# Performance work log

Hardware: AMD Instinct MI355X
Metric: run time of the kernel (lower is better)

The kernel has to match this reference:

```python
import math
import jax, jax.numpy as jnp
from jax import lax
import numpy as np

D_MODEL = 1024
BATCH = 8
SEQ = 8192
DEPTH = 2

PLE_DIM = 256
D_FF = 2816
DA_QK_DIM = 64
DA_V_DIM = 2 * DA_QK_DIM
DA_HEADS = (D_MODEL // 2) // DA_V_DIM
DA_WIDTH = DA_HEADS * DA_V_DIM
SSM_GROUP = 16
SSM_WIDTH = D_MODEL // 4
SSM_GROUPS = SSM_WIDTH // SSM_GROUP
SSM_STATE = 64
SA_HEAD_DIM = 64
SA_WIDTH = D_MODEL // 4
SA_HEADS = SA_WIDTH // SA_HEAD_DIM
IDX_HEADS = 8
IDX_DIM = 32
TOPK_MAX = 256
REL_BUCKETS = 32
REL_MAX_DIST = 128
N_ATT_HEADS = DA_HEADS + SA_HEADS
Q_BLOCK = 128
D_MIX = DA_WIDTH + SSM_WIDTH + SA_WIDTH
ALPHA = (2 * DEPTH) ** 0.25
BETA = (8 * DEPTH) ** -0.25
LN_EPS = 1e-5
IN_SIZES = (DA_HEADS * 2 * DA_QK_DIM, DA_HEADS * 2 * DA_QK_DIM, DA_HEADS * DA_V_DIM,
            SSM_WIDTH,
            SA_HEADS * SA_HEAD_DIM, SA_HEAD_DIM, SA_HEAD_DIM,
            IDX_HEADS * IDX_DIM, IDX_DIM, IDX_HEADS)
IN_COLS = sum(IN_SIZES)


def layer_norm(x, g, b):
    xf = x.astype(jnp.float32)
    mu = xf.mean(-1, keepdims=True)
    var = jnp.square(xf - mu).mean(-1, keepdims=True)
    return ((xf - mu) * lax.rsqrt(var + LN_EPS) * g + b).astype(x.dtype)


def rms_norm(x, g):
    xf = x.astype(jnp.float32)
    return (xf * lax.rsqrt(jnp.mean(xf * xf, -1, keepdims=True) + LN_EPS) * g).astype(x.dtype)


def swiglu(x, w_gate, w_up, w_down):
    return (jax.nn.silu(x @ w_gate) * (x @ w_up)) @ w_down


def t5_bucket(rel):
    n = jnp.maximum(rel, 0)
    max_exact = REL_BUCKETS // 2
    nf = jnp.maximum(n, 1).astype(jnp.float32)
    large = max_exact + (jnp.log(nf / max_exact) / math.log(REL_MAX_DIST / max_exact)
                         * (REL_BUCKETS - max_exact)).astype(jnp.int32)
    large = jnp.minimum(large, REL_BUCKETS - 1)
    return jnp.where(n < max_exact, n, large)


def diff_attention(q, k, v, lam, bias_table):
    bsz, L, H = q.shape[0], q.shape[1], q.shape[2]
    nb = L // Q_BLOCK
    scale = DA_QK_DIM ** -0.5
    key_pos = jnp.arange(L)
    q_blocks = q.reshape(bsz, nb, Q_BLOCK, H, 2, DA_QK_DIM).swapaxes(0, 1)

    def block(args):
        qb, start = args
        qpos = start + jnp.arange(Q_BLOCK)
        rel = qpos[:, None] - key_pos[None, :]
        bias = bias_table[t5_bucket(rel)].transpose(2, 0, 1).astype(jnp.float32)
        s = jnp.einsum('bqhcd,bshcd->bhcqs', qb, k).astype(jnp.float32) * scale + bias[None, :, None]
        s = jnp.where(rel >= 0, s, -jnp.inf)
        pr = jax.nn.softmax(s, axis=-1)
        a = (pr[:, :, 0] - lam * pr[:, :, 1]).astype(v.dtype)
        return jnp.einsum('bhqs,bshe->bqhe', a, v)

    o = lax.map(block, (q_blocks, jnp.arange(nb) * Q_BLOCK))
    return o.swapaxes(0, 1).reshape(bsz, L, H, DA_V_DIM)


def _ssm_combine(e1, e2):
    a1r, a1i, b1r, b1i = e1
    a2r, a2i, b2r, b2i = e2
    return (a2r * a1r - a2i * a1i, a2r * a1i + a2i * a1r,
            a2r * b1r - a2i * b1i + b2r, a2r * b1i + a2i * b1r + b2i)


def s5_ssm(u, lam_re, lam_im, log_dt, b_re, b_im, c_re, c_im, d_skip, w_glu):
    f32 = jnp.float32
    bsz, L, _ = u.shape
    ug = u.reshape(bsz, L, SSM_GROUPS, SSM_GROUP).astype(f32)
    dt = jnp.exp(log_dt.astype(f32))[:, None]
    lr, li = lam_re.astype(f32), lam_im.astype(f32)
    mag = jnp.exp(lr * dt)
    ab_re, ab_im = mag * jnp.cos(li * dt), mag * jnp.sin(li * dt)
    den = lr * lr + li * li
    nr, ni = ab_re - 1.0, ab_im
    f_re, f_im = (nr * lr + ni * li) / den, (ni * lr - nr * li) / den
    br, bi = b_re.astype(f32), b_im.astype(f32)
    bb_re = f_re[..., None] * br - f_im[..., None] * bi
    bb_im = f_re[..., None] * bi + f_im[..., None] * br
    bu_re = jnp.einsum('gpc,blgc->blgp', bb_re, ug)
    bu_im = jnp.einsum('gpc,blgc->blgp', bb_im, ug)
    a_re = jnp.broadcast_to(ab_re, bu_re.shape)
    a_im = jnp.broadcast_to(ab_im, bu_re.shape)
    _, _, x_re, x_im = lax.associative_scan(_ssm_combine, (a_re, a_im, bu_re, bu_im), axis=1)
    y = (jnp.einsum('gcp,blgp->blgc', c_re.astype(f32), x_re)
         - jnp.einsum('gcp,blgp->blgc', c_im.astype(f32), x_im))
    y = y + d_skip.astype(f32).reshape(SSM_GROUPS, SSM_GROUP) * ug
    y = jax.nn.gelu(y.reshape(bsz, L, SSM_WIDTH))
    y = y * jax.nn.sigmoid(y @ w_glu.astype(f32))
    return y.astype(u.dtype)


def dsa_attention(q, k, v, qi, ki, wi, bias_table):
    bsz, L = q.shape[0], q.shape[1]
    topk = min(TOPK_MAX, L // 4)
    nb = L // Q_BLOCK
    key_pos = jnp.arange(L)
    scale = SA_HEAD_DIM ** -0.5
    w_scale = IDX_HEADS ** -0.5 * IDX_DIM ** -0.5

    def to_blocks(a):
        return a.reshape(bsz, nb, Q_BLOCK, *a.shape[2:]).swapaxes(0, 1)

    def block(args):
        qb, qib, wib, start = args
        qpos = start + jnp.arange(Q_BLOCK)
        iscore = jax.nn.relu(jnp.einsum('bqhd,bsd->bqhs', qib, ki).astype(jnp.float32))
        iscore = jnp.einsum('bqhs,bqh->bqs', iscore, wib.astype(jnp.float32) * w_scale)
        iscore = jnp.where(key_pos[None, :] <= qpos[:, None], iscore, -jnp.inf)
        _, idx = lax.top_k(iscore, topk)
        k_sel = jax.vmap(lambda kk, ii: kk[ii])(k, idx)
        v_sel = jax.vmap(lambda vv, ii: vv[ii])(v, idx)
        rel = qpos[None, :, None] - idx
        bias = bias_table[t5_bucket(rel)].transpose(0, 3, 1, 2).astype(jnp.float32)
        s = jnp.einsum('bqhd,bqkd->bhqk', qb, k_sel).astype(jnp.float32) * scale + bias
        s = jnp.where((rel >= 0)[:, None], s, -jnp.inf)
        pr = jax.nn.softmax(s, axis=-1).astype(v.dtype)
        return jnp.einsum('bhqk,bqkd->bqhd', pr, v_sel)

    o = lax.map(block, (to_blocks(q), to_blocks(qi), to_blocks(wi), jnp.arange(nb) * Q_BLOCK))
    return o.swapaxes(0, 1).reshape(bsz, L, SA_WIDTH)


def hybrid_mixer(x, w_in, w_o, lam_q1, lam_k1, lam_q2, lam_k2, lam_init, subln_g,
                 ssm_lam_re, ssm_lam_im, ssm_log_dt, ssm_b_re, ssm_b_im, ssm_c_re, ssm_c_im,
                 ssm_d, ssm_w_glu, rel_bias):
    bsz, L, _ = x.shape
    h = x @ w_in
    offsets = [int(o) for o in np.cumsum(IN_SIZES)[:-1]]
    da_q, da_k, da_v, ssm_u, sa_q, sa_k, sa_v, ix_q, ix_k, ix_w = jnp.split(h, offsets, axis=-1)
    lam = (jnp.exp(jnp.sum(lam_q1.astype(jnp.float32) * lam_k1))
           - jnp.exp(jnp.sum(lam_q2.astype(jnp.float32) * lam_k2)) + lam_init)
    o_da = diff_attention(da_q.reshape(bsz, L, DA_HEADS, 2, DA_QK_DIM),
                          da_k.reshape(bsz, L, DA_HEADS, 2, DA_QK_DIM),
                          da_v.reshape(bsz, L, DA_HEADS, DA_V_DIM),
                          lam, rel_bias[:, :DA_HEADS])
    o_da = (rms_norm(o_da, subln_g) * (1.0 - lam_init)).reshape(bsz, L, DA_WIDTH)
    o_ssm = s5_ssm(ssm_u, ssm_lam_re, ssm_lam_im, ssm_log_dt, ssm_b_re, ssm_b_im,
                   ssm_c_re, ssm_c_im, ssm_d, ssm_w_glu)
    o_sa = dsa_attention(sa_q.reshape(bsz, L, SA_HEADS, SA_HEAD_DIM), sa_k, sa_v,
                         ix_q.reshape(bsz, L, IDX_HEADS, IDX_DIM), ix_k, ix_w,
                         rel_bias[:, DA_HEADS:])
    return jnp.concatenate([o_da, o_ssm, o_sa], axis=-1) @ w_o


def setup_inputs(seed: int = 0) -> dict:
    key = jax.random.key(seed)
    ks = iter(jax.random.split(key, 40))
    f32 = jnp.float32

    def nrm(shape, scale):
        return jax.random.normal(next(ks), shape, f32) * scale

    def gain(shape):
        return 1.0 + nrm(shape, 0.02)

    N = DEPTH
    n_idx = jnp.arange(SSM_STATE, dtype=f32)
    log_dt = jax.random.uniform(next(ks), (N, SSM_GROUPS), f32, math.log(1e-3), math.log(1e-1))
    return {
        'x': nrm((BATCH, SEQ, D_MODEL), 1.0),
        'p': nrm((DEPTH, BATCH, SEQ, PLE_DIM), 1.0),
        'rel_bias': nrm((REL_BUCKETS, N_ATT_HEADS), 0.5),
        'ffn1_w_gate': nrm((N, D_MODEL, D_FF), D_MODEL ** -0.5),
        'ffn1_w_up': nrm((N, D_MODEL, D_FF), D_MODEL ** -0.5),
        'ffn1_w_down': nrm((N, D_FF, D_MODEL), D_FF ** -0.5 * BETA),
        'ln1_g': gain((N, D_MODEL)),
        'ln1_b': nrm((N, D_MODEL), 0.02),
        'w_in': nrm((N, D_MODEL, IN_COLS), D_MODEL ** -0.5),
        'w_o': nrm((N, D_MIX, D_MODEL), D_MIX ** -0.5 * BETA),
        'da_lam_q1': nrm((N, DA_QK_DIM), 0.1),
        'da_lam_k1': nrm((N, DA_QK_DIM), 0.1),
        'da_lam_q2': nrm((N, DA_QK_DIM), 0.1),
        'da_lam_k2': nrm((N, DA_QK_DIM), 0.1),
        'da_subln_g': gain((N, DA_V_DIM)),
        'ssm_lam_re': -0.5 + nrm((N, SSM_GROUPS, SSM_STATE), 0.01),
        'ssm_lam_im': jnp.pi * n_idx + nrm((N, SSM_GROUPS, SSM_STATE), 0.01),
        'ssm_log_dt': log_dt,
        'ssm_b_re': nrm((N, SSM_GROUPS, SSM_STATE, SSM_GROUP), (2.0 * SSM_GROUP) ** -0.5),
        'ssm_b_im': nrm((N, SSM_GROUPS, SSM_STATE, SSM_GROUP), (2.0 * SSM_GROUP) ** -0.5),
        'ssm_c_re': nrm((N, SSM_GROUPS, SSM_GROUP, SSM_STATE), SSM_STATE ** -0.5),
        'ssm_c_im': nrm((N, SSM_GROUPS, SSM_GROUP, SSM_STATE), SSM_STATE ** -0.5),
        'ssm_d': nrm((N, SSM_WIDTH), 1.0),
        'ssm_w_glu': nrm((N, SSM_WIDTH, SSM_WIDTH), SSM_WIDTH ** -0.5),
        'ln2_g': gain((N, D_MODEL)),
        'ln2_b': nrm((N, D_MODEL), 0.02),
# ... rest of the reference not shown
```

## Files before the change

### kernel.hip

```cpp
#include <hip/hip_runtime.h>
#include <hip/hip_cooperative_groups.h>
#include <stdint.h>
#include <math.h>
#include <stdio.h>
#include <string.h>
namespace cg = cooperative_groups;

#ifndef MULTI_LAUNCH
#define MULTI_LAUNCH 0
#endif

typedef unsigned short u16;
typedef __attribute__((ext_vector_type(8))) short bf16x8;
typedef __attribute__((ext_vector_type(4))) short s16x4;
typedef __attribute__((ext_vector_type(16))) float f32x16;
typedef __attribute__((ext_vector_type(4))) unsigned u32x4;
typedef __attribute__((ext_vector_type(2))) unsigned u32x2;

#define DI __device__ __forceinline__
#define MFMA32(a, b, c) __builtin_amdgcn_mfma_f32_32x32x16_bf16((a), (b), (c), 0, 0, 0)

constexpr int T_ = 65536;
constexpr int L_ = 8192;
constexpr int D_ = 1024;
constexpr int FF_ = 2816;
constexpr float ALPHA_ = 1.41421356237309515f;
constexpr float LN_EPS_ = 1e-5f;
constexpr float LOG2E_ = 1.44269504088896341f;
constexpr int LDS_BYTES = 73728;

constexpr size_t SZ_WGU = (size_t)5632 * 1024 * 2;
constexpr size_t SZ_WD = (size_t)1024 * 2816 * 2;
constexpr size_t SZ_WIN = (size_t)2560 * 1024 * 2;
constexpr size_t SZ_WO = (size_t)1024 * 1024 * 2;
constexpr size_t SZ_WGLU = (size_t)256 * 256 * 2;
constexpr size_t SZ_WPG = (size_t)1024 * 1024 * 2;
constexpr size_t SZ_WPP = (size_t)1024 * 256 * 2;
constexpr size_t OFF_WGU1 = 0;
constexpr size_t OFF_WD1 = OFF_WGU1 + 2 * SZ_WGU;
constexpr size_t OFF_WGU2 = OFF_WD1 + 2 * SZ_WD;
constexpr size_t OFF_WD2 = OFF_WGU2 + 2 * SZ_WGU;
constexpr size_t OFF_WIN = OFF_WD2 + 2 * SZ_WD;
constexpr size_t OFF_WO = OFF_WIN + 2 * SZ_WIN;
constexpr size_t OFF_WGLU = OFF_WO + 2 * SZ_WO;
constexpr size_t OFF_WPG = OFF_WGLU + 2 * SZ_WGLU;
constexpr size_t OFF_WPP = OFF_WPG + 2 * SZ_WPG;
constexpr size_t OFF_COEFA = OFF_WPP + 2 * SZ_WPP;
constexpr size_t OFF_COEFB = OFF_COEFA + 2 * 16 * 64 * 16;
constexpr size_t OFF_LAM = OFF_COEFB + 2 * 16 * 64 * 16 * 8;
constexpr size_t OFF_BIAS = OFF_LAM + 256;
constexpr size_t OFF_XB = OFF_BIAS + 8 * 129 * 4 + 32;
constexpr size_t OFF_PB = OFF_XB + (size_t)T_ * 1024 * 2;
constexpr size_t OFF_H = OFF_PB + (size_t)2 * T_ * 256 * 2;
constexpr size_t SZ_H = (size_t)384 << 20;
constexpr size_t OFF_CC = OFF_H + SZ_H;
constexpr size_t OFF_CANDK = OFF_CC + (size_t)T_ * 1024 * 2;
constexpr int CAP_ = 2048;
constexpr size_t OFF_CANDI = OFF_CANDK + (size_t)512 * 32 * CAP_ * 4;
constexpr size_t WS_END = OFF_CANDI + (size_t)512 * 32 * CAP_ * 2;
constexpr size_t MB_ = (size_t)1 << 20;
constexpr size_t M_QD = 0, M_KD = 64 * MB_, M_VT = 128 * MB_, M_U = 192 * MB_, M_QS = 256 * MB_, M_QI = 288 * MB_, M_YG = 320 * MB_,
                 M_KS = 352 * MB_, M_VS = 360 * MB_, M_KI = 368 * MB_, M_WI = 372 * MB_, M_SEND = 374 * MB_;

struct Params {
  const float* in[33];
  float* out;
  char* ws;
};

DI int tidx() { int t = threadIdx.x; asm volatile("" : "+v"(t)); return t; }
#define GAS __attribute__((address_space(1)))
DI size_t opaque0() { size_t z = 0; asm volatile("" : "+s"(z)); return z; }
DI char* WS(const Params& P) { return P.ws + opaque0(); }
DI float* OUTP(const Params& P) { return P.out + opaque0(); }
DI const float* INP(const Params& P, int i) { return P.in[i]; }
typedef __bf16 bf16v2_ __attribute__((ext_vector_type(2)));
typedef float f32v2_ __attribute__((ext_vector_type(2)));
DI u16 f2bf(float x) { const __bf16 h = (__bf16)x; return __builtin_bit_cast(u16, h); }
DI float bf2f(u16 v) { return __uint_as_float(((unsigned)v) << 16); }
DI unsigned pack2(float a, float b) { f32v2_ v; v.x = a; v.y = b; const bf16v2_ h = __builtin_convertvector(v, bf16v2_); return __builtin_bit_cast(unsigned, h); }
DI int crow(int i, int hh) { return (i & 3) + 8 * (i >> 2) + 4 * hh; }
DI float sigmoidf_(float x) { return __builtin_amdgcn_rcpf(1.f + __expf(-x)); }
DI float wave_sum(float v) { for (int o = 32; o > 0; o >>= 1) v += __shfl_xor(v, o); return v; }
DI float wave_max(float v) { for (int o = 32; o > 0; o >>= 1) v = fmaxf(v, __shfl_xor(v, o)); return v; }
DI f32x16 zero16() { f32x16 z; for (int i = 0; i < 16; i++) z[i] = 0.f; return z; }
DI bf16x8 pack8(const f32x16& x, int s) {
  union { unsigned u[4]; bf16x8 v; } t;
  t.u[0] = pack2(x[8 * s + 0], x[8 * s + 1]); t.u[1] = pack2(x[8 * s + 2], x[8 * s + 3]);
  t.u[2] = pack2(x[8 * s + 4], x[8 * s + 5]); t.u[3] = pack2(x[8 * s + 6], x[8 * s + 7]);
  return t.v;
}

constexpr int GS_ = 72;
constexpr int GT_ = 128 * GS_;

struct GemmPre { u32x4 a0[4], b0[4], a1[4], b1[4]; };
#define G_LOAD(RA, RB, T) _Pragma("unroll") for (int i = 0; i < 4; i++) { RA[i] = *(const u32x4*)(Ap + (size_t)i * 32 * lda + (T) * 64); RB[i] = *(const u32x4*)(Bp + (size_t)i * 32 * ldb + (T) * 64); }
DI void gemm_prefetch(GemmPre& R, const u16* __restrict__ A, int lda, const u16* __restrict__ B, int ldb) {
  const int tid = tidx();
  const int srow = tid >> 3, sk = (tid & 7) * 8;
  const u16* Ap = A + (size_t)srow * lda + sk;
  const u16* Bp = B + (size_t)srow * ldb + sk;
  G_LOAD(R.a0, R.b0, 0)
  G_LOAD(R.a1, R.b1, 1)
}
DI void gemm_main(f32x16 (&acc)[2][2], GemmPre& R, const u16* __restrict__ A, int lda, const u16* __restrict__ B, int ldb, int K, u16* sm) {
  const int tid = tidx(), lane = tid & 63, wave = tid >> 6;
  const int wm = wave >> 1, wn = wave & 1, r = lane & 31, hh = lane >> 5;
  const int srow = tid >> 3, sk = (tid & 7) * 8;
  const u16* Ap = A + (size_t)srow * lda + sk;
  const u16* Bp = B + (size_t)srow * ldb + sk;
#define G_STORE(RA, RB, BUF) { u16* d_ = sm + (BUF) * 2 * GT_; _Pragma("unroll") for (int i = 0; i < 4; i++) { *(u32x4*)(d_ + (srow + i * 32) * GS_ + sk) = RA[i]; *(u32x4*)(d_ + GT_ + (srow + i * 32) * GS_ + sk) = RB[i]; } }
#define G_COMPUTE(BUF) { const u16* sA = sm + (BUF) * 2 * GT_; const u16* sB = sA + GT_; \
    _Pragma("unroll") for (int ks = 0; ks < 4; ks++) { \
      const bf16x8 fa0 = *(const bf16x8*)(sA + (wm * 64 + r) * GS_ + ks * 16 + hh * 8); \
      const bf16x8 fa1 = *(const bf16x8*)(sA + (wm * 64 + 32 + r) * GS_ + ks * 16 + hh * 8); \
      const bf16x8 fb0 = *(const bf16x8*)(sB + (wn * 64 + r) * GS_ + ks * 16 + hh * 8); \
      const bf16x8 fb1 = *(const bf16x8*)(sB + (wn * 64 + 32 + r) * GS_ + ks * 16 + hh * 8); \
      acc[0][0] = MFMA32(fa0, fb0, acc[0][0]); acc[0][1] = MFMA32(fa0, fb1, acc[0][1]); \
      acc[1][0] = MFMA32(fa1, fb0, acc[1][0]); acc[1][1] = MFMA32(fa1, fb1, acc[1][1]); } }
  const int nk = K >> 6;
  __syncthreads();
  G_STORE(R.a0, R.b0, 0)
  G_LOAD(R.a0, R.b0, 2)
  __syncthreads();
  int kt = 0;
#pragma unroll 1
  for (; kt + 4 < nk; kt += 2) {
    G_COMPUTE(0)
    G_STORE(R.a1, R.b1, 1)
    __syncthreads();
    G_LOAD(R.a1, R.b1, kt + 3)
    G_COMPUTE(1)
    G_STORE(R.a0, R.b0, 0)
    __syncthreads();
    G_LOAD(R.a0, R.b0, kt + 4)
  }
  G_COMPUTE(0)
  G_STORE(R.a1, R.b1, 1)
  __syncthreads();
  G_LOAD(R.a1, R.b1, kt + 3)
  G_COMPUTE(1)
  G_STORE(R.a0, R.b0, 0)
  __syncthreads();
  G_COMPUTE(0)
  G_STORE(R.a1, R.b1, 1)
  __syncthreads();
  G_COMPUTE(1)
#undef G_STORE
#undef G_COMPUTE
}
#undef G_LOAD

DI bool tile_at(int it, int bid, int nb, int TM, int TN, int& tm, int& tn) {
  if ((nb & 7) == 0 && (TM & 63) == 0) {
    const int xcd = bid & 7, lw = bid >> 3, nlw = nb >> 3;
    const int lt = lw + it * nlw, per = (TM >> 3) * TN;
    if (lt >= per) return false;
    const int g = lt / (4 * TN), rem = lt - g * 4 * TN;
    tn = rem >> 2; tm = xcd * (TM >> 3) + g * 4 + (rem & 3);
    return true;
  } else {
    const int t = bid + it * nb;
    if (t >= TM * TN) return false;
    tn = t / TM; tm = t - tn * TM;
    return true;
  }
}

template <class AF, class BF, class EPI>
DI void gemm_phase(int TM, int TN, int K, int lda, int ldb, AF a_of, BF b_of, EPI epi, int bid, int nb, u16* sm) {
  GemmPre R;
  int tm, tn;
  bool have = tile_at(0, bid, nb, TM, TN, tm, tn);
  if (have) gemm_prefetch(R, a_of(tm), lda, b_of(tn), ldb);
  for (int it = 0; have; it++) {
    f32x16 acc[2][2] = {{zero16(), zero16()}, {zero16(), zero16()}};
    gemm_main(acc, R, a_of(tm), lda, b_of(tn), ldb, K, sm);
    int tm2 = 0, tn2 = 0;
    const bool have2 = tile_at(it + 1, bid, nb, TM, TN, tm2, tn2);
    if (have2) gemm_prefetch(R, a_of(tm2), lda, b_of(tn2), ldb);
    epi(acc, tm, tn);
    have = have2; tm = tm2; tn = tn2;
  }
}

DI void transpose_job(const float* __restrict__ src, int K, int N, u16* __restrict__ dst, int mode, int bid, int nb, float* tile) {
  const int tid = tidx();
  const int tk = K >> 6, tn = (N + 63) >> 6;
  for (int t = bid; t < tk * tn; t += nb) {
    const int k0 = (t % tk) * 64, n0 = (t / tk) * 64;
    __syncthreads();
#pragma unroll 4
    for (int i = 0; i < 16; i++) {
      const int k = i * 4 + (tid >> 6), n = tid & 63;
      tile[k * 65 + n] = (n0 + n < N) ? src[(size_t)(k0 + k) * N + n0 + n] : 0.f;
    }
    __syncthreads();
#pragma unroll 4
    for (int i = 0; i < 16; i++) {
      const int n = i * 4 + (tid >> 6), k = tid & 63;
      const int ng = n0 + n;
      if (ng < N) {
        int row = ng;
        if (mode == 1) row = (ng >> 5) * 64 + (ng & 31);
        else if (mode == 2) row = (ng >> 5) * 64 + 32 + (ng & 31);
        dst[(size_t)row * K + k0 + k] = f2bf(tile[k * 65 + n]);
      }
    }
  }
}

DI void phase_prep(const Params& P, int bid, int nb, char* smem) {
  float* tile = (float*)smem;
  char* ws = WS(P);
  for (int l = 0; l < 2; l++) {
    transpose_job(INP(P, 3) + (size_t)l * 1024 * FF_, 1024, FF_, (u16*)(ws + OFF_WGU1 + l * SZ_WGU), 1, bid, nb, tile);
    transpose_job(INP(P, 4) + (size_t)l * 1024 * FF_, 1024, FF_, (u16*)(ws + OFF_WGU1 + l * SZ_WGU), 2, bid, nb, tile);
    transpose_job(INP(P, 5) + (size_t)l * FF_ * 1024, FF_, 1024, (u16*)(ws + OFF_WD1 + l * SZ_WD), 0, bid, nb, tile);
    transpose_job(INP(P, 26) + (size_t)l * 1024 * FF_, 1024, FF_, (u16*)(ws + OFF_WGU2 + l * SZ_WGU), 1, bid, nb, tile);
    transpose_job(INP(P, 27) + (size_t)l * 1024 * FF_, 1024, FF_, (u16*)(ws + OFF_WGU2 + l * SZ_WGU), 2, bid, nb, tile);
    transpose_job(INP(P, 28) + (size_t)l * FF_ * 1024, FF_, 1024, (u16*)(ws + OFF_WD2 + l * SZ_WD), 0, bid, nb, tile);
    transpose_job(INP(P, 8) + (size_t)l * 1024 * 2472, 1024, 2472, (u16*)(ws + OFF_WIN + l * SZ_WIN), 0, bid, nb, tile);
    transpose_job(INP(P, 9) + (size_t)l * 1024 * 1024, 1024, 1024, (u16*)(ws + OFF_WO + l * SZ_WO), 0, bid, nb, tile);
    transpose_job(INP(P, 23) + (size_t)l * 256 * 256, 256, 256, (u16*)(ws + OFF_WGLU + l * SZ_WGLU), 0, bid, nb, tile);
    transpose_job(INP(P, 30) + (size_t)l * 1024 * 1024, 1024, 1024, (u16*)(ws + OFF_WPG + l * SZ_WPG), 0, bid, nb, tile);
    transpose_job(INP(P, 29) + (size_t)l * 256 * 1024, 256, 1024, (u16*)(ws + OFF_WPP + l * SZ_WPP), 0, bid, nb, tile);
    u16* win = (u16*)(ws + OFF_WIN + l * SZ_WIN);
    for (int i = bid * 256 + tidx(); i < 88 * 1024; i += nb * 256) win[(size_t)2472 * 1024 + i] = 0;
  }
  const size_t gt = (size_t)bid * 256 + tidx(), gs = (size_t)nb * 256;
  {
    const float4* x4 = (const float4*)INP(P, 0);
    uint2* xb = (uint2*)(ws + OFF_XB);
    for (size_t i = gt; i < (size_t)T_ * 1024 / 4; i += gs) { float4 v = x4[i]; xb[i] = make_uint2(pack2(v.x, v.y), pack2(v.z, v.w)); }
    const float4* p4 = (const float4*)INP(P, 1);
    uint2* pb = (uint2*)(ws + OFF_PB);
    for (size_t i = gt; i < (size_t)2 * T_ * 256 / 4; i += gs) { float4 v = p4[i]; pb[i] = make_uint2(pack2(v.x, v.y), pack2(v.z, v.w)); }
  }
  if (gt < 2 * 16 * 64) {
    const int l = (int)gt >> 10, g = ((int)gt >> 6) & 15, p = (int)gt & 63;
    const int gi = (l * 16 + g) * 64 + p;
    const double lr = INP(P, 15)[gi], li = INP(P, 16)[gi];
    const double dt = exp((double)INP(P, 17)[l * 16 + g]);
    const double mag = exp(lr * dt);
    const double ar = mag * cos(li * dt), ai = mag * sin(li * dt);
    const double mag5 = exp(512.0 * lr * dt);
    const double a5r = mag5 * cos(512.0 * li * dt), a5i = mag5 * sin(512.0 * li * dt);
    ((float4*)(ws + OFF_COEFA))[gi] = make_float4((float)ar, (float)ai, (float)a5r, (float)a5i);
    const double den = lr * lr + li * li, nr = ar - 1.0, ni = ai;
    const double fr = (nr * lr + ni * li) / den, fi = (ni * lr - nr * li) / den;
    float2* cb = (float2*)(ws + OFF_COEFB) + (size_t)gi * 16;
    for (int c = 0; c < 16; c++) {
      const double br = INP(P, 18)[(size_t)gi * 16 + c], bi = INP(P, 19)[(size_t)gi * 16 + c];
      cb[c] = make_float2((float)(fr * br - fi * bi), (float)(fr * bi + fi * br));
    }
  }
  if (gt < 8 * 129) {
    const int hd = (int)gt / 129, n = (int)gt - hd * 129;
    int bk = n;
    if (n >= 16) { bk = 16 + (int)(log((double)n / 16.0) / log(8.0) * 16.0); bk = bk < 31 ? bk : 31; }
    ((float*)(ws + OFF_BIAS))[gt] = INP(P, 2)[bk * 8 + hd];
  }
  if (gt < 2) {
    const int l = (int)gt;
    float s1 = 0.f, s2 = 0.f;
    for (int i = 0; i < 64; i++) { s1 += INP(P, 10)[l * 64 + i] * INP(P, 11)[l * 64 + i]; s2 += INP(P, 12)[l * 64 + i] * INP(P, 13)[l * 64 + i]; }
    const float lam_init = 0.8f - 0.6f * expf(-0.3f * (float)l);
    ((float*)(ws + OFF_LAM))[l] = expf(s1) - expf(s2) + lam_init;
  }
}

DI void phase_ffn_up(const u16* __restrict__ Xb, const u16* __restrict__ Wgu, u16* __restrict__ H, int bid, int nb, u16* sm) {
  const int lane = tidx() & 63, wave = tidx() >> 6, wm = wave >> 1, wn = wave & 1, r = lane & 31, hh = lane >> 5;
  gemm_phase(512, 44, 1024, 1024, 1024,
    [&](int tm) { return Xb + (size_t)tm * 128 * 1024; }, [&](int tn) { return Wgu + (size_t)tn * 128 * 1024; },
    [&](f32x16 (&acc)[2][2], int tm, int tn) {
      const int j = tn * 64 + wn * 32 + r;
#pragma unroll
      for (int mi = 0; mi < 2; mi++)
#pragma unroll
        for (int i = 0; i < 16; i++) {
          const int row = tm * 128 + wm * 64 + mi * 32 + crow(i, hh);
          const float g = acc[mi][0][i], u = acc[mi][1][i];
          H[(size_t)row * FF_ + j] = f2bf(g * sigmoidf_(g) * u);
        }
    }, bid, nb, sm);
}

DI void phase_ffn_down(const u16* __restrict__ H, const u16* __restrict__ Wd, const float* xin, float* xout, const u16* __restrict__ ple, int bid, int nb, u16* sm) {
  const int lane = tidx() & 63, wave = tidx() >> 6, wm = wave >> 1, wn = wave & 1, r = lane & 31, hh = lane >> 5;
  gemm_phase(512, 8, FF_, FF_, FF_,
    [&](int tm) { return H + (size_t)tm * 128 * FF_; }, [&](int tn) { return Wd + (size_t)tn * 128 * FF_; },
    [&](f32x16 (&acc)[2][2], int tm, int tn) {
#pragma unroll
      for (int mi = 0; mi < 2; mi++)
#pragma unroll
        for (int ni = 0; ni < 2; ni++)
#pragma unroll
          for (int i = 0; i < 16; i++) {
            const size_t o = (size_t)(tm * 128 + wm * 64 + mi * 32 + crow(i, hh)) * 1024 + tn * 128 + wn * 64 + ni * 32 + r;
            float v = ALPHA_ * xin[o] + 0.5f * acc[mi][ni][i];
            if (ple) v += bf2f(ple[o]);
            xout[o] = v;
          }
    }, bid, nb, sm);
}

DI void phase_w_o(const u16* __restrict__ CC, const u16* __restrict__ Wo, float* x, int bid, int nb, u16* sm) {
  const int lane = tidx() & 63, wave = tidx() >> 6, wm = wave >> 1, wn = wave & 1, r = lane & 31, hh = lane >> 5;
  gemm_phase(512, 8, 1024, 1024, 1024,
    [&](int tm) { return CC + (size_t)tm * 128 * 1024; }, [&](int tn) { return Wo + (size_t)tn * 128 * 1024; },
    [&](f32x16 (&acc)[2][2], int tm, int tn) {
#pragma unroll
      for (int mi = 0; mi < 2; mi++)
#pragma unroll
        for (int ni = 0; ni < 2; ni++)
#pragma unroll
          for (int i = 0; i < 16; i++) {
            const size_t o = (size_t)(tm * 128 + wm * 64 + mi * 32 + crow(i, hh)) * 1024 + tn * 128 + wn * 64 + ni * 32 + r;
            x[o] = ALPHA_ * x[o] + acc[mi][ni][i];
          }
    }, bid, nb, sm);
}

DI void phase_glu(const u16* __restrict__ Yg, const u16* __restrict__ Wglu, u16* __restrict__ CC, int bid, int nb, u16* sm) {
  const int lane = tidx() & 63, wave = tidx() >> 6, wm = wave >> 1, wn = wave & 1, r = lane & 31, hh = lane >> 5;
  gemm_phase(512, 2, 256, 256, 256,
    [&](int tm) { return Yg + (size_t)tm * 128 * 256; }, [&](int tn) { return Wglu + (size_t)tn * 128 * 256; },
    [&](f32x16 (&acc)[2][2], int tm, int tn) {
#pragma unroll
      for (int mi = 0; mi < 2; mi++)
#pragma unroll
        for (int ni = 0; ni < 2; ni++)
#pragma unroll
          for (int i = 0; i < 16; i++) {
            const int row = tm * 128 + wm * 64 + mi * 32 + crow(i, hh), col = tn * 128 + wn * 64 + ni * 32 + r;
// ... 67 lines not shown
              const int cc = c - 512;
              Kd[((size_t)((((int)(row >> 13) * 4 + (cc >> 7)) * 2 + ((cc >> 6) & 1))) * L_ + (row & 8191)) * 64 + (cc & 63)] = f2bf(v);
            }
            else if (c0 < 1792) U[row * 256 + (c - 1536)] = v;
            else if (c0 < 2048) Qs[row * 256 + (c - 1792)] = f2bf(v);
            else if (c0 < 2112) Ks[row * 64 + (c - 2048)] = f2bf(v);
            else if (c0 < 2176) Vs[row * 64 + (c - 2112)] = f2bf(v);
            else if (c0 < 2432) Qi[row * 256 + (c - 2176)] = f2bf(v);
            else if (c0 < 2464) Ki[row * 32 + (c - 2432)] = f2bf(v);
            else if (c0 == 2464) { if (r < 8) Wi[row * 8 + r] = v * 0.0625f; }
          }
        }
      }
    }
  }, bid, nb, sm);
}

DI void phase_ln(float* x, u16* __restrict__ xb, const float* __restrict__ g, const float* __restrict__ bta, int bid, int nb) {
  const int lane = tidx() & 63, wave = tidx() >> 6;
  float4 gg[4], bb[4];
#pragma unroll
  for (int i = 0; i < 4; i++) { gg[i] = *(const float4*)(g + i * 256 + lane * 4); bb[i] = *(const float4*)(bta + i * 256 + lane * 4); }
  constexpr int RB = 4;
  for (int row0 = (bid * 4 + wave) * RB; row0 < T_; row0 += nb * 4 * RB) {
    float4 v[RB][4];
#pragma unroll
    for (int rr = 0; rr < RB; rr++)
#pragma unroll
      for (int i = 0; i < 4; i++) v[rr][i] = *(const float4*)(x + (size_t)(row0 + rr) * 1024 + i * 256 + lane * 4);
    float s[RB], q[RB];
#pragma unroll
    for (int rr = 0; rr < RB; rr++) {
      s[rr] = 0.f;
#pragma unroll
      for (int i = 0; i < 4; i++) s[rr] += v[rr][i].x + v[rr][i].y + v[rr][i].z + v[rr][i].w;
    }
#pragma unroll
    for (int o = 32; o > 0; o >>= 1)
#pragma unroll
      for (int rr = 0; rr < RB; rr++) s[rr] += __shfl_xor(s[rr], o);
#pragma unroll
    for (int rr = 0; rr < RB; rr++) {
      const float mu = s[rr] * (1.f / 1024.f);
      q[rr] = 0.f;
#pragma unroll
      for (int i = 0; i < 4; i++) {
        v[rr][i].x -= mu; v[rr][i].y -= mu; v[rr][i].z -= mu; v[rr][i].w -= mu;
        q[rr] += v[rr][i].x * v[rr][i].x + v[rr][i].y * v[rr][i].y + v[rr][i].z * v[rr][i].z + v[rr][i].w * v[rr][i].w;
      }
    }
#pragma unroll
    for (int o = 32; o > 0; o >>= 1)
#pragma unroll
      for (int rr = 0; rr < RB; rr++) q[rr] += __shfl_xor(q[rr], o);
#pragma unroll
    for (int rr = 0; rr < RB; rr++) {
      const float rs = rsqrtf(q[rr] * (1.f / 1024.f) + LN_EPS_);
#pragma unroll
      for (int i = 0; i < 4; i++) {
        float4 o;
        o.x = v[rr][i].x * rs * gg[i].x + bb[i].x; o.y = v[rr][i].y * rs * gg[i].y + bb[i].y;
        o.z = v[rr][i].z * rs * gg[i].z + bb[i].z; o.w = v[rr][i].w * rs * gg[i].w + bb[i].w;
        *(float4*)(x + (size_t)(row0 + rr) * 1024 + i * 256 + lane * 4) = o;
        *(uint2*)(xb + (size_t)(row0 + rr) * 1024 + i * 256 + lane * 4) = make_uint2(pack2(o.x, o.y), pack2(o.z, o.w));
      }
    }
  }
}

DI float gelu_tanh(float x) { const float u = 0.7978845608028654f * (x + 0.044715f * x * x * x); return 0.5f * x * (1.f + tanhf(u)); }

typedef __attribute__((ext_vector_type(4))) float f32x4;
template <bool OUT>
DI void ssm_scan(const Params& P, int layer, int widx, char* mb, char* smem) {
  const int lane = tidx() & 63, wave = tidx() >> 6;
  const int b = widx >> 8, g = (widx >> 4) & 15, ch = widx & 15;
  const int gi = (layer * 16 + g) * 64 + lane;
  const float4 ca = ((const float4*)(WS(P) + OFF_COEFA))[gi];
  const float2* cbp = (const float2*)(WS(P) + OFF_COEFB) + (size_t)gi * 16;
  float bre[16], bim[16];
#pragma unroll
  for (int c = 0; c < 16; c++) { float2 t = cbp[c]; bre[c] = t.x; bim[c] = t.y; }
  const float* U = (const float*)(mb + M_U);
  float2* Send = (float2*)(mb + M_SEND);
  const size_t sbase = (size_t)((b * 16 + g) * 16) * 64 + lane;
  float xr = 0.f, xi = 0.f;
  float am[32];
  float4 dsk4 = make_float4(0.f, 0.f, 0.f, 0.f);
  float* Xs = (float*)smem + wave * (128 * 17);
  const int lm = lane & 15, lq = lane >> 4;
  if (OUT) {
    for (int j = 0; j < ch; j++) {
      const float2 e = Send[sbase + (size_t)j * 64];
      const float nr = ca.z * xr - ca.w * xi + e.x, ni = ca.z * xi + ca.w * xr + e.y;
      xr = nr; xi = ni;
    }
    const float* cre = INP(P, 20) + ((size_t)(layer * 16 + g) * 16 + lm) * 64;
    const float* cim = INP(P, 21) + ((size_t)(layer * 16 + g) * 16 + lm) * 64;
#pragma unroll
    for (int kb = 0; kb < 32; kb++) {
      const int kk = 4 * kb + lq;
      am[kb] = (kb < 16) ? cre[kk] : -cim[kk - 64];
    }
    dsk4 = *(const float4*)(INP(P, 22) + layer * 256 + g * 16 + 4 * lq);
  }
  u16* Yg = (u16*)(mb + M_YG);
  const size_t tok0 = (size_t)b * L_ + ch * 512;
  const float* ub = U + (tok0 + (lane >> 2)) * 256 + g * 16 + (lane & 3) * 4;
  float4 cur = *(const float4*)ub;
#pragma unroll 1
  for (int blk = 0; blk < 32; blk++) {
    const float4 nxt = *(const float4*)(ub + (size_t)min(blk + 1, 31) * 16 * 256);
#pragma unroll
    for (int s16 = 0; s16 < 16; s16++) {
      float uu[16];
#pragma unroll
      for (int c = 0; c < 16; c++) {
        const float comp = ((c & 3) == 0) ? cur.x : ((c & 3) == 1) ? cur.y : ((c & 3) == 2) ? cur.z : cur.w;
        uu[c] = __int_as_float(__builtin_amdgcn_readlane(__float_as_int(comp), 4 * s16 + (c >> 2)));
      }
      float br4[4] = {0.f, 0.f, 0.f, 0.f}, bi4[4] = {0.f, 0.f, 0.f, 0.f};
#pragma unroll
      for (int c = 0; c < 16; c++) { br4[c & 3] += bre[c] * uu[c]; bi4[c & 3] += bim[c] * uu[c]; }
      const float br = (br4[0] + br4[1]) + (br4[2] + br4[3]), bi = (bi4[0] + bi4[1]) + (bi4[2] + bi4[3]);
      const float nr = ca.x * xr - ca.y * xi + br, ni = ca.x * xi + ca.y * xr + bi;
      xr = nr; xi = ni;
      if (OUT) { Xs[lane * 17 + s16] = xr; Xs[(64 + lane) * 17 + s16] = xi; }
    }
    if (OUT) {
      __builtin_amdgcn_wave_barrier();
      f32x4 acc = {0.f, 0.f, 0.f, 0.f}, acc2 = {0.f, 0.f, 0.f, 0.f};
#pragma unroll
      for (int kb = 0; kb < 32; kb += 2) {
        const float bv0 = Xs[(4 * kb + lq) * 17 + lm], bv1 = Xs[(4 * kb + 4 + lq) * 17 + lm];
        acc = __builtin_amdgcn_mfma_f32_16x16x4f32(am[kb], bv0, acc, 0, 0, 0);
        acc2 = __builtin_amdgcn_mfma_f32_16x16x4f32(am[kb + 1], bv1, acc2, 0, 0, 0);
      }
      acc += acc2;
      __builtin_amdgcn_wave_barrier();
      const size_t tok = tok0 + blk * 16 + lm;
      const float4 u4 = *(const float4*)(U + tok * 256 + g * 16 + 4 * lq);
      const float y0 = gelu_tanh(acc[0] + dsk4.x * u4.x), y1 = gelu_tanh(acc[1] + dsk4.y * u4.y);
      const float y2 = gelu_tanh(acc[2] + dsk4.z * u4.z), y3 = gelu_tanh(acc[3] + dsk4.w * u4.w);
      *(uint2*)(Yg + tok * 256 + g * 16 + 4 * lq) = make_uint2(pack2(y0, y1), pack2(y2, y3));
    }
    cur = nxt;
  }
  if (!OUT) Send[sbase + (size_t)ch * 64] = make_float2(xr, xi);
}

constexpr int KS_ = 72, VS_ = 68;
DI void da_item(const Params& P, int layer, int b, int h, int qt, char* mb, char* smem) {
  const int tid = tidx(), lane = tid & 63, wave = tid >> 6, r = lane & 31, hh = lane >> 5;
  u16* sK = (u16*)smem;
  u16* sV = sK + 64 * KS_;
  float* sbias = (float*)(sV + 128 * VS_);
  u16* sQw = (u16*)(smem + 28672) + (tidx() >> 6) * 32 * KS_;
  const u16* Qd = (const u16*)(mb + M_QD); const u16* Kd = (const u16*)(mb + M_KD); const u16* Vt = (const u16*)(mb + M_VT);
  u16* CC = (u16*)(WS(P) + OFF_CC);
  const int q0 = qt * 128, qw = q0 + wave * 32, qp = qw + r;
  const size_t tokq = (size_t)b * L_ + qp;
  __syncthreads();
  if (tid < 129) sbias[tid] = ((const float*)(WS(P) + OFF_BIAS))[h * 129 + tid] * LOG2E_;
  __syncthreads();
  const float bfar = sbias[128];
  const float SC = 0.125f * LOG2E_;
  const int nkt = (q0 + 128) >> 6;
  const float lam = ((const float*)(WS(P) + OFF_LAM))[layer];
  const int krow_l = tid >> 3, kch = (tid & 7) * 8;
#pragma unroll 1
  for (int c = 0; c < 2; c++) {
#pragma unroll
    for (int ks = 0; ks < 4; ks++) *(bf16x8*)(sQw + r * KS_ + ks * 16 + hh * 8) = *(const bf16x8*)(Qd + tokq * 512 + h * 128 + c * 64 + ks * 16 + hh * 8);
    f32x16 o[4] = {zero16(), zero16(), zero16(), zero16()};
    float m = -INFINITY, l = 0.f;
    const u16* Kbase = Kd + ((size_t)(((b * 4 + h) * 2 + c)) * L_ + krow_l) * 64 + kch;
    const u16* Vbase = Vt + ((size_t)((b * 4 + h) * 128) * 128 + krow_l) * 64 + kch;
    u32x4 rk[2], rv[4];
#pragma unroll
    for (int i = 0; i < 2; i++) rk[i] = *(const u32x4*)(Kbase + (size_t)(i * 32) * 64);
#pragma unroll
    for (int i = 0; i < 4; i++) rv[i] = *(const u32x4*)(Vbase + (size_t)(i * 32) * 64);
#pragma unroll 1
    for (int kt = 0; kt < nkt; kt++) {
      __syncthreads();
#pragma unroll
      for (int i = 0; i < 2; i++) *(u32x4*)(sK + (krow_l + i * 32) * KS_ + kch) = rk[i];
#pragma unroll
      for (int i = 0; i < 4; i++) {
        u32x2* d = (u32x2*)(sV + (krow_l + i * 32) * VS_ + kch);
        u32x2 lo2, hi2; lo2.x = rv[i].x; lo2.y = rv[i].y; hi2.x = rv[i].z; hi2.y = rv[i].w;
        d[0] = lo2; d[1] = hi2;
      }
      __syncthreads();
      {
        const int ktn = min(kt + 1, nkt - 1);
#pragma unroll
        for (int i = 0; i < 2; i++) rk[i] = *(const u32x4*)(Kbase + (size_t)(ktn * 64 + i * 32) * 64);
#pragma unroll
        for (int i = 0; i < 4; i++) rv[i] = *(const u32x4*)(Vbase + (size_t)ktn * 8192 + (size_t)(i * 32) * 64);
      }
      if (kt * 64 <= qw + 31) {
        f32x16 s[2];
#pragma unroll
        for (int kb = 0; kb < 2; kb++) {
          s[kb] = zero16();
#pragma unroll
          for (int ks = 0; ks < 4; ks++) {
            const bf16x8 kf = *(const bf16x8*)(sK + (kb * 32 + r) * KS_ + ks * 16 + hh * 8);
            const bf16x8 qf = *(const bf16x8*)(sQw + r * KS_ + ks * 16 + hh * 8);
            s[kb] = MFMA32(kf, qf, s[kb]);
          }
        }
        const bool nearb = (kt * 64 + 63 + 128 > qw);
        float mx = -INFINITY;
        if (nearb) {
#pragma unroll
          for (int kb = 0; kb < 2; kb++)
#pragma unroll
            for (int i = 0; i < 16; i++) {
              const int dist = qp - (kt * 64 + kb * 32 + crow(i, hh));
              const float bv = sbias[min(max(dist, 0), 128)];
              float t = s[kb][i] * SC + bv;
              t = (dist >= 0) ? t : -INFINITY;
              s[kb][i] = t; mx = fmaxf(mx, t);
              if ((i & 7) == 7) __builtin_amdgcn_sched_barrier(0);
            }
        } else {
#pragma unroll
          for (int kb = 0; kb < 2; kb++)
#pragma unroll
            for (int i = 0; i < 16; i++) { const float t = s[kb][i] * SC + bfar; s[kb][i] = t; mx = fmaxf(mx, t); }
        }
        mx = fmaxf(mx, __shfl_xor(mx, 32));
        const float mn = fmaxf(m, mx);
        const float corr = __builtin_amdgcn_exp2f(m - mn);
        m = mn;
        float ls = 0.f;
#pragma unroll
        for (int kb = 0; kb < 2; kb++)
#pragma unroll
          for (int i = 0; i < 16; i++) { const float p = __builtin_amdgcn_exp2f(s[kb][i] - mn); s[kb][i] = p; ls += p; }
        l = l * corr + ls;
        if (__ballot(corr != 1.f) != 0ull) {
#pragma unroll
          for (int dt = 0; dt < 4; dt++)
#pragma unroll
            for (int i = 0; i < 16; i++) o[dt][i] *= corr;
        }
#pragma unroll
        for (int kb = 0; kb < 2; kb++)
#pragma unroll
          for (int s2 = 0; s2 < 2; s2++) {
            const bf16x8 pf = pack8(s[kb], s2);
#pragma unroll
            for (int dt = 0; dt < 4; dt++) {
              const u16* vp = sV + (dt * 32 + r) * VS_ + kb * 32 + s2 * 16 + 4 * hh;
              const s16x4 lo = *(const s16x4*)vp, hi = *(const s16x4*)(vp + 8);
              const bf16x8 vf = __builtin_shufflevector(lo, hi, 0, 1, 2, 3, 4, 5, 6, 7);
              o[dt] = MFMA32(vf, pf, o[dt]);
            }
            __builtin_amdgcn_sched_barrier(0);
          }
      }
    }
    const float lt = l + __shfl_xor(l, 32);
    const float inv = 1.f / lt;
    size_t tq = tokq;
    asm volatile("" : "+v"(tq));
    u16* obase = CC + tq * 1024 + h * 128 + 4 * hh;
    if (c == 0) {
#pragma unroll
      for (int dt = 0; dt < 4; dt++)
#pragma unroll
        for (int g4 = 0; g4 < 4; g4++) {
          *(uint2*)(obase + dt * 32 + 8 * g4) = make_uint2(pack2(o[dt][4 * g4] * inv, o[dt][4 * g4 + 1] * inv), pack2(o[dt][4 * g4 + 2] * inv, o[dt][4 * g4 + 3] * inv));
        }
    } else {
      float ss = 0.f;
#pragma unroll
      for (int dt = 0; dt < 4; dt++)
#pragma unroll
        for (int g4 = 0; g4 < 4; g4++) {
          const uint2 pv = *(const uint2*)(obase + dt * 32 + 8 * g4);
          const float a4[4] = {bf2f((u16)(pv.x & 0xffff)), bf2f((u16)(pv.x >> 16)), bf2f((u16)(pv.y & 0xffff)), bf2f((u16)(pv.y >> 16))};
#pragma unroll
          for (int e = 0; e < 4; e++) { const float v = a4[e] - lam * o[dt][4 * g4 + e] * inv; o[dt][4 * g4 + e] = v; ss = __builtin_fmaf(v, v, ss); }
        }
      ss += __shfl_xor(ss, 32);
      const float lam_init = 0.8f - 0.6f * __expf(-0.3f * (float)layer);
      const float rn = rsqrtf(ss * (1.f / 128.f) + LN_EPS_) * (1.f - lam_init);
      int hh2 = hh;
      asm volatile("" : "+v"(hh2));
      const float* sg = INP(P, 14) + layer * 128 + 4 * hh2;
#pragma unroll
      for (int dt = 0; dt < 4; dt++)
#pragma unroll
        for (int g4 = 0; g4 < 4; g4++) {
          const int dv = dt * 32 + 8 * g4 + 4 * hh;
          const float4 gv = *(const float4*)(sg + dt * 32 + 8 * g4);
          uint2 w = make_uint2(pack2(o[dt][4 * g4] * rn * gv.x, o[dt][4 * g4 + 1] * rn * gv.y),
                               pack2(o[dt][4 * g4 + 2] * rn * gv.z, o[dt][4 * g4 + 3] * rn * gv.w));
          *(uint2*)(obase + dv - 4 * hh) = w;
        }
    }
  }
}

DI unsigned sortkey(float f) { const unsigned u = __float_as_uint(f + 0.f); return u ^ (((unsigned)((int)u >> 31)) | 0x80000000u); }

DI void dsa_item(const Params& P, int layer, int b, int qt, char* mb, char* smem) {
  const int tid = tidx(), lane = tid & 63, wave = tid >> 6, r = lane & 31, hh = lane >> 5;
  unsigned* hist = (unsigned*)smem;
  float* sP = (float*)smem;
  float* sQ = (float*)(smem + 16384);
  u16* sidx = (u16*)(smem + 32896);
  unsigned* meta = (unsigned*)(smem + 49280);
  float* sbias = (float*)(smem + 50304);
  const u16* Qi = (const u16*)(mb + M_QI); const u16* Ki = (const u16*)(mb + M_KI); const float* Wi = (const float*)(mb + M_WI);
  const u16* Qs = (const u16*)(mb + M_QS); const u16* Ks = (const u16*)(mb + M_KS); const u16* Vs = (const u16*)(mb + M_VS);
  u16* CC = (u16*)(WS(P) + OFF_CC);
  const int q0 = qt * 32;
  const int qp = q0 + r;
  const size_t tokb = (size_t)b * L_;
  const int nk32 = qt + 1;
  const bool radix = (q0 >= 256);
  __syncthreads();
  for (int i = tid; i < 4 * 129; i += 256) sbias[i] = ((const float*)(WS(P) + OFF_BIAS))[4 * 129 + i];
  meta[tid] = (tid >= 32 && tid < 64) ? 256u : 0u;
  char* sQi = smem + 52384;
  float* sWi = (float*)(smem + 69280);
  constexpr int CAPL_ = 64;
  unsigned* lK = (unsigned*)smem;
  u16* lI = (u16*)(smem + 32 * CAPL_ * 4);
  {
    const int row = tid >> 3, ch = tid & 7;
    const uint4* src = (const uint4*)(Qi + (tokb + q0 + row) * 256 + ch * 32);
    uint4* dst = (uint4*)(sQi + row * 528 + ch * 64);
    dst[0] = src[0]; dst[1] = src[1]; dst[2] = src[2]; dst[3] = src[3];
    sWi[tid] = Wi[(tokb + q0) * 8 + tid];
  }
  int pass = radix ? 0 : 4;
  bool fast = false;
#pragma unroll 1
  while (true) {
    __syncthreads();
    if (pass < 4) { for (int i = tid; i < 32 * 257; i += 256) hist[i] = 0u; }
    __syncthreads();
    const unsigned pref = meta[r];
    const unsigned krem = meta[32 + r];
    auto elems = [&](const f32x16& sc, const int kt, const int lim) __attribute__((always_inline)) {
      if (pass == 0) {
#pragma unroll
        for (int i = 0; i < 16; i++) {
          const int kp = kt * 32 + crow(i, hh);
          const unsigned key = sortkey(sc[i]);
          const unsigned bin = (kp <= lim) ? (key >> 24) : 256u;
          atomicAdd(&hist[r * 257 + bin], 1u);
        }
      } else if (pass < 4) {
        const int sh = 24 - 8 * pass;
#pragma unroll
        for (int i = 0; i < 16; i++) {
          const int kp = kt * 32 + crow(i, hh);
          const unsigned key = sortkey(sc[i]);
          if ((key >> (sh + 8)) == pref && kp <= lim) atomicAdd(&hist[r * 257 + ((key >> sh) & 255u)], 1u);
        }
      } else if (pass == 5) {
        unsigned mc = 0u, ms = 0u;
        unsigned keys[16];
#pragma unroll
        for (int i = 0; i < 16; i++) {
          const int kp = kt * 32 + crow(i, hh);
          keys[i] = sortkey(sc[i]);
          const unsigned bt = keys[i] >> 16;
          const bool valid = (kp <= lim);
          ms |= (valid && bt > pref) ? (1u << i) : 0u;
          mc |= (valid && bt == pref) ? (1u << i) : 0u;
        }
        unsigned base_c = 0u, base_s = 0u;
        if (mc) base_c = atomicAdd(&meta[128 + r], (unsigned)__popc(mc));
        if (ms) base_s = atomicAdd(&meta[64 + r], (unsigned)__popc(ms));
#pragma unroll
        for (int i = 0; i < 16; i++) {
          const int kp = kt * 32 + crow(i, hh);
          if ((mc >> i) & 1u) {
            const unsigned cp = base_c + (unsigned)__popc(mc & ((1u << i) - 1u));
            if (cp < (unsigned)CAPL_) { lK[r * CAPL_ + cp] = keys[i]; lI[r * CAPL_ + cp] = (u16)kp; }
          }
          if ((ms >> i) & 1u) {
            const unsigned pos = base_s + (unsigned)__popc(ms & ((1u << i) - 1u));
            if (pos < 256u) sidx[r * 256 + pos] = (u16)kp;
          }
        }
      } else {
#pragma unroll
        for (int i = 0; i < 16; i++) {
          const int kp = kt * 32 + crow(i, hh);
          const unsigned key = sortkey(sc[i]);
          bool sel = (kp <= lim);
          if (radix) {
            sel = sel && (key >= pref);
            if (sel && key == pref) sel = atomicAdd(&meta[96 + r], 1u) < krem;
          }
          if (sel) { const unsigned pos = atomicAdd(&meta[64 + r], 1u); if (pos < 256u) sidx[r * 256 + pos] = (u16)kp; }
        }
      }
    };
    const int klast = nk32 - 1;
    bf16x8 nA0 = {0, 0, 0, 0, 0, 0, 0, 0}, nA1 = nA0, nB0 = nA0, nB1 = nA0;
    if (wave < nk32) {
      const int ka = wave, kb2 = min(wave + 4, klast);
      nA0 = *(const bf16x8*)(Ki + (tokb + ka * 32 + r) * 32 + hh * 8);
      nA1 = *(const bf16x8*)(Ki + (tokb + ka * 32 + r) * 32 + 16 + hh * 8);
      nB0 = *(const bf16x8*)(Ki + (tokb + kb2 * 32 + r) * 32 + hh * 8);
      nB1 = *(const bf16x8*)(Ki + (tokb + kb2 * 32 + r) * 32 + 16 + hh * 8);
    }
#pragma unroll 1
// ... 272 lines not shown
```

Measured before the change: 18.22 ms.

## Use direct global-to-LDS async loads in GEMM and double-buffer DiffAttn K/V tiles

The GEMM mainloop drops its register-staged prefetch and instead issues global_load_lds transfers straight into a double-buffered, XOR-swizzled LDS layout, with one barrier per k-step. The DiffAttn kernel now double-buffers its K/V shared tiles: it stages the next tile into the alternate buffer while computing on the current one, cutting one barrier per iteration. Together these aim to free registers and overlap memory traffic with MFMA work. The cost is more LDS per block, and correctness now depends on the new swizzle indexing and the vmcnt waits.

```diff
diff --git a/kernel.hip b/kernel.hip
--- a/kernel.hip
+++ b/kernel.hip
@@ -94,63 +94,49 @@
 constexpr int GS_ = 72;
 constexpr int GT_ = 128 * GS_;
 
-struct GemmPre { u32x4 a0[4], b0[4], a1[4], b1[4]; };
-#define G_LOAD(RA, RB, T) _Pragma("unroll") for (int i = 0; i < 4; i++) { RA[i] = *(const u32x4*)(Ap + (size_t)i * 32 * lda + (T) * 64); RB[i] = *(const u32x4*)(Bp + (size_t)i * 32 * ldb + (T) * 64); }
-DI void gemm_prefetch(GemmPre& R, const u16* __restrict__ A, int lda, const u16* __restrict__ B, int ldb) {
-  const int tid = tidx();
-  const int srow = tid >> 3, sk = (tid & 7) * 8;
-  const u16* Ap = A + (size_t)srow * lda + sk;
-  const u16* Bp = B + (size_t)srow * ldb + sk;
-  G_LOAD(R.a0, R.b0, 0)
-  G_LOAD(R.a1, R.b1, 1)
-}
-DI void gemm_main(f32x16 (&acc)[2][2], GemmPre& R, const u16* __restrict__ A, int lda, const u16* __restrict__ B, int ldb, int K, u16* sm) {
+constexpr int GST_ = 32768;
+DI void gemm_stage(const u16* __restrict__ A, int lda, const u16* __restrict__ B, int ldb, int kt, char* sbuf) {
+  const int tid = tidx(), lane = tid & 63, wave = __builtin_amdgcn_readfirstlane(tid >> 6);
+  const int pp = lane >> 4, pos = lane & 15;
+#pragma unroll
+  for (int i = 0; i < 4; i++) {
+    const int blk = i * 4 + wave;
+    const int p = blk * 4 + pp;
+    const int row = 2 * p + (pos >> 3), c8 = (pos & 7) ^ (p & 7);
+    const u16* ga = A + (size_t)row * lda + kt * 64 + c8 * 8;
+    const u16* gb = B + (size_t)row * ldb + kt * 64 + c8 * 8;
+    __builtin_amdgcn_global_load_lds((const GAS void*)ga, (__attribute__((address_space(3))) void*)(sbuf + blk * 1024), 16, 0, 0);
+    __builtin_amdgcn_global_load_lds((const GAS void*)gb, (__attribute__((address_space(3))) void*)(sbuf + 16384 + blk * 1024), 16, 0, 0);
+  }
+}
+DI void gemm_main(f32x16 (&acc)[2][2], const u16* __restrict__ A, int lda, const u16* __restrict__ B, int ldb, int K, u16* sm) {
   const int tid = tidx(), lane = tid & 63, wave = tid >> 6;
   const int wm = wave >> 1, wn = wave & 1, r = lane & 31, hh = lane >> 5;
-  const int srow = tid >> 3, sk = (tid & 7) * 8;
-  const u16* Ap = A + (size_t)srow * lda + sk;
-  const u16* Bp = B + (size_t)srow * ldb + sk;
-#define G_STORE(RA, RB, BUF) { u16* d_ = sm + (BUF) * 2 * GT_; _Pragma("unroll") for (int i = 0; i < 4; i++) { *(u32x4*)(d_ + (srow + i * 32) * GS_ + sk) = RA[i]; *(u32x4*)(d_ + GT_ + (srow + i * 32) * GS_ + sk) = RB[i]; } }
-#define G_COMPUTE(BUF) { const u16* sA = sm + (BUF) * 2 * GT_; const u16* sB = sA + GT_; \
-    _Pragma("unroll") for (int ks = 0; ks < 4; ks++) { \
-      const bf16x8 fa0 = *(const bf16x8*)(sA + (wm * 64 + r) * GS_ + ks * 16 + hh * 8); \
-      const bf16x8 fa1 = *(const bf16x8*)(sA + (wm * 64 + 32 + r) * GS_ + ks * 16 + hh * 8); \
-      const bf16x8 fb0 = *(const bf16x8*)(sB + (wn * 64 + r) * GS_ + ks * 16 + hh * 8); \
-      const bf16x8 fb1 = *(const bf16x8*)(sB + (wn * 64 + 32 + r) * GS_ + ks * 16 + hh * 8); \
-      acc[0][0] = MFMA32(fa0, fb0, acc[0][0]); acc[0][1] = MFMA32(fa0, fb1, acc[0][1]); \
-      acc[1][0] = MFMA32(fa1, fb0, acc[1][0]); acc[1][1] = MFMA32(fa1, fb1, acc[1][1]); } }
+  char* sb = (char*)sm;
+  const int rowa = wm * 64 + r, rowb = wn * 64 + r;
+  const int baseA = (rowa >> 1) * 256 + ((rowa & 1) << 7), xa = (rowa >> 1) & 7;
+  const int baseB = 16384 + (rowb >> 1) * 256 + ((rowb & 1) << 7), xb = (rowb >> 1) & 7;
   const int nk = K >> 6;
+  asm volatile("s_waitcnt vmcnt(0)" ::: "memory");
   __syncthreads();
-  G_STORE(R.a0, R.b0, 0)
-  G_LOAD(R.a0, R.b0, 2)
-  __syncthreads();
-  int kt = 0;
 #pragma unroll 1
-  for (; kt + 4 < nk; kt += 2) {
-    G_COMPUTE(0)
-    G_STORE(R.a1, R.b1, 1)
-    __syncthreads();
-    G_LOAD(R.a1, R.b1, kt + 3)
-    G_COMPUTE(1)
-    G_STORE(R.a0, R.b0, 0)
-    __syncthreads();
-    G_LOAD(R.a0, R.b0, kt + 4)
-  }
-  G_COMPUTE(0)
-  G_STORE(R.a1, R.b1, 1)
-  __syncthreads();
-  G_LOAD(R.a1, R.b1, kt + 3)
-  G_COMPUTE(1)
-  G_STORE(R.a0, R.b0, 0)
-  __syncthreads();
-  G_COMPUTE(0)
-  G_STORE(R.a1, R.b1, 1)
-  __syncthreads();
-  G_COMPUTE(1)
-#undef G_STORE
-#undef G_COMPUTE
-}
-#undef G_LOAD
+  for (int kt = 0; kt < nk; kt++) {
+    if (kt + 1 < nk) gemm_stage(A, lda, B, ldb, kt + 1, sb + ((kt + 1) & 1) * GST_);
+    const char* st = sb + (kt & 1) * GST_;
+#pragma unroll
+    for (int ks = 0; ks < 4; ks++) {
+      const int ca = ((ks * 2 + hh) ^ xa) << 4, cb = ((ks * 2 + hh) ^ xb) << 4;
+      const bf16x8 fa0 = *(const bf16x8*)(st + baseA + ca);
+      const bf16x8 fa1 = *(const bf16x8*)(st + baseA + 4096 + ca);
+      const bf16x8 fb0 = *(const bf16x8*)(st + baseB + cb);
+      const bf16x8 fb1 = *(const bf16x8*)(st + baseB + 4096 + cb);
+      acc[0][0] = MFMA32(fa0, fb0, acc[0][0]); acc[0][1] = MFMA32(fa0, fb1, acc[0][1]);
+      acc[1][0] = MFMA32(fa1, fb0, acc[1][0]); acc[1][1] = MFMA32(fa1, fb1, acc[1][1]);
+    }
+    asm volatile("s_waitcnt vmcnt(0)" ::: "memory");
+    __syncthreads();
+  }
+}
 
 DI bool tile_at(int it, int bid, int nb, int TM, int TN, int& tm, int& tn) {
   if ((nb & 7) == 0 && (TM & 63) == 0) {
@@ -170,19 +156,20 @@
 
 template <class AF, class BF, class EPI>
 DI void gemm_phase(int TM, int TN, int K, int lda, int ldb, AF a_of, BF b_of, EPI epi, int bid, int nb, u16* sm) {
-  GemmPre R;
   int tm, tn;
   bool have = tile_at(0, bid, nb, TM, TN, tm, tn);
-  if (have) gemm_prefetch(R, a_of(tm), lda, b_of(tn), ldb);
+  __syncthreads();
+  if (have) gemm_stage(a_of(tm), lda, b_of(tn), ldb, 0, (char*)sm);
   for (int it = 0; have; it++) {
     f32x16 acc[2][2] = {{zero16(), zero16()}, {zero16(), zero16()}};
-    gemm_main(acc, R, a_of(tm), lda, b_of(tn), ldb, K, sm);
+    gemm_main(acc, a_of(tm), lda, b_of(tn), ldb, K, sm);
     int tm2 = 0, tn2 = 0;
     const bool have2 = tile_at(it + 1, bid, nb, TM, TN, tm2, tn2);
-    if (have2) gemm_prefetch(R, a_of(tm2), lda, b_of(tn2), ldb);
+    if (have2) gemm_stage(a_of(tm2), lda, b_of(tn2), ldb, 0, (char*)sm);
     epi(acc, tm, tn);
     have = have2; tm = tm2; tn = tn2;
   }
+  asm volatile("s_waitcnt vmcnt(0)" ::: "memory");
 }
 
 DI void transpose_job(const float* __restrict__ src, int K, int N, u16* __restrict__ dst, int mode, int bid, int nb, float* tile) {
@@ -556,10 +543,10 @@
 constexpr int KS_ = 72, VS_ = 68;
 DI void da_item(const Params& P, int layer, int b, int h, int qt, char* mb, char* smem) {
   const int tid = tidx(), lane = tid & 63, wave = tid >> 6, r = lane & 31, hh = lane >> 5;
-  u16* sK = (u16*)smem;
-  u16* sV = sK + 64 * KS_;
-  float* sbias = (float*)(sV + 128 * VS_);
-  u16* sQw = (u16*)(smem + 28672) + (tidx() >> 6) * 32 * KS_;
+  u16* sK0 = (u16*)smem;
+  u16* sV0 = sK0 + 2 * 64 * KS_;
+  float* sbias = (float*)(sV0 + 2 * 128 * VS_);
+  u16* sQw = (u16*)(smem + 54272) + (tidx() >> 6) * 32 * KS_;
   const u16* Qd = (const u16*)(mb + M_QD); const u16* Kd = (const u16*)(mb + M_KD); const u16* Vt = (const u16*)(mb + M_VT);
   u16* CC = (u16*)(WS(P) + OFF_CC);
   const int q0 = qt * 128, qw = q0 + wave * 32, qp = qw + r;
@@ -585,25 +572,23 @@
     for (int i = 0; i < 2; i++) rk[i] = *(const u32x4*)(Kbase + (size_t)(i * 32) * 64);
 #pragma unroll
     for (int i = 0; i < 4; i++) rv[i] = *(const u32x4*)(Vbase + (size_t)(i * 32) * 64);
+#define DA_STAGE(BUF) { u16* sKw = sK0 + (BUF) * 64 * KS_; u16* sVw = sV0 + (BUF) * 128 * VS_; \
+      _Pragma("unroll") for (int i = 0; i < 2; i++) *(u32x4*)(sKw + (krow_l + i * 32) * KS_ + kch) = rk[i]; \
+      _Pragma("unroll") for (int i = 0; i < 4; i++) { u32x2* d = (u32x2*)(sVw + (krow_l + i * 32) * VS_ + kch); \
+        u32x2 lo2, hi2; lo2.x = rv[i].x; lo2.y = rv[i].y; hi2.x = rv[i].z; hi2.y = rv[i].w; d[0] = lo2; d[1] = hi2; } }
+#define DA_FETCH(T) { const int ktn_ = min((T), nkt - 1); \
+      _Pragma("unroll") for (int i = 0; i < 2; i++) rk[i] = *(const u32x4*)(Kbase + (size_t)(ktn_ * 64 + i * 32) * 64); \
+      _Pragma("unroll") for (int i = 0; i < 4; i++) rv[i] = *(const u32x4*)(Vbase + (size_t)ktn_ * 8192 + (size_t)(i * 32) * 64); }
+    __syncthreads();
+    DA_STAGE(0)
+    DA_FETCH(1)
+    __syncthreads();
 #pragma unroll 1
     for (int kt = 0; kt < nkt; kt++) {
-      __syncthreads();
-#pragma unroll
-      for (int i = 0; i < 2; i++) *(u32x4*)(sK + (krow_l + i * 32) * KS_ + kch) = rk[i];
-#pragma unroll
-      for (int i = 0; i < 4; i++) {
-        u32x2* d = (u32x2*)(sV + (krow_l + i * 32) * VS_ + kch);
-        u32x2 lo2, hi2; lo2.x = rv[i].x; lo2.y = rv[i].y; hi2.x = rv[i].z; hi2.y = rv[i].w;
-        d[0] = lo2; d[1] = hi2;
-      }
-      __syncthreads();
-      {
-        const int ktn = min(kt + 1, nkt - 1);
-#pragma unroll
-        for (int i = 0; i < 2; i++) rk[i] = *(const u32x4*)(Kbase + (size_t)(ktn * 64 + i * 32) * 64);
-#pragma unroll
-        for (int i = 0; i < 4; i++) rv[i] = *(const u32x4*)(Vbase + (size_t)ktn * 8192 + (size_t)(i * 32) * 64);
-      }
+      const u16* sK = sK0 + (kt & 1) * 64 * KS_;
+      const u16* sV = sV0 + (kt & 1) * 128 * VS_;
+      if (kt + 1 < nkt) { DA_STAGE((kt + 1) & 1) }
+      DA_FETCH(kt + 2)
       if (kt * 64 <= qw + 31) {
         f32x16 s[2];
 #pragma unroll
@@ -667,7 +652,10 @@
             __builtin_amdgcn_sched_barrier(0);
           }
       }
-    }
+      __syncthreads();
+    }
+#undef DA_STAGE
+#undef DA_FETCH
     const float lt = l + __shfl_xor(l, 32);
     const float inv = 1.f / lt;
     size_t tq = tokq;
```

New measurement: 17.96 ms. No clear change (-1.4%).
